# Kernel tuning notes

Measured on AMD Instinct MI355X. Metric: run time of the kernel, lower is better.

## Reference

```python
"""Two layers of a bidirectional hybrid encoder trunk with parallel gated token mixers.

Each layer:
  x <- x + RMSNorm_post( W_out( sum_i sigmoid(gate_i(h)) * P_i(branch_i) ) ),  h = RMSNorm_pre(x)
  x <- x + RMSNorm_post( ConvGatedMLP( RMSNorm_pre(x) ) )
Branches (all read h through ONE combined input projection):
  A: grouped-query attention, per-head RMS q/k norm, 2-D axial rotary over the token grid,
     bidirectional, swept in 128-query blocks.
  B: multi-scale centred average pooling (windows 2/4/8/16 per channel group) minus identity,
     per-group linear map, per-channel scale.
  C: 2-D neighbourhood attention over the grid (8 x 16 clamped window, gathered keys/values),
     learned per-head relative-offset bias.
Input  x: (BATCH, SEQ, D_MODEL) float32.  Output: (BATCH, SEQ, D_MODEL).
"""
import jax, jax.numpy as jnp
from jax import lax
import numpy as np

D_MODEL = 1024
BATCH = 16
SEQ = 2048
DEPTH = 2

GRID_W = 64
HEAD_DIM = 64
A_HEADS = 8
A_KV_HEADS = 2
A_GROUPS = A_HEADS // A_KV_HEADS
Q_BLOCK = 128
ROPE_THETA = 10000.0
POOL_WINDOWS = (2, 4, 8, 16)
POOL_GROUP = 128
POOL_WIDTH = POOL_GROUP * len(POOL_WINDOWS)
C_HEADS = 8
NA_ROWS = 8
NA_COLS = 16
A_Q = A_HEADS * HEAD_DIM
A_KV = A_KV_HEADS * HEAD_DIM
C_W = C_HEADS * HEAD_DIM
N_BRANCH = 3
BRANCH_WIDTH = 512
IN_WIDTHS = (A_Q, A_KV, A_KV, POOL_WIDTH, C_W, C_W, C_W, N_BRANCH * D_MODEL)
D_IN = sum(IN_WIDTHS)
D_FF = 2816
CONV_W = 3
EPS = 1e-6


def rmsnorm(x, g):
    xf = x.astype(jnp.float32)
    y = xf * lax.rsqrt(jnp.mean(xf * xf, axis=-1, keepdims=True) + EPS)
    return (y * g.astype(jnp.float32)).astype(x.dtype)


def rope_axis(x, pos):
    dim = x.shape[-1]
    half = dim // 2
    freqs = ROPE_THETA ** (-jnp.arange(0, dim, 2, dtype=jnp.float32) / dim)
    ang = pos.astype(jnp.float32)[:, None] * freqs[None, :]
    cos = jnp.cos(ang)[:, None, :]
    sin = jnp.sin(ang)[:, None, :]
    xf = x.astype(jnp.float32)
    x1, x2 = xf[..., :half], xf[..., half:]
    out = jnp.concatenate([x1 * cos - x2 * sin, x1 * sin + x2 * cos], axis=-1)
    return out.astype(x.dtype)


def rope_2d(x, row, col):
    half = x.shape[-1] // 2
    return jnp.concatenate([rope_axis(x[..., :half], row), rope_axis(x[..., half:], col)], axis=-1)


def global_axial_attention(q, k, v, gq, gk):
    B, S = q.shape[0], q.shape[1]
    t = jnp.arange(S)
    row, col = t // GRID_W, t % GRID_W
    q = rmsnorm(q.reshape(B, S, A_HEADS, HEAD_DIM), gq)
    k = rmsnorm(k.reshape(B, S, A_KV_HEADS, HEAD_DIM), gk)
    v = v.reshape(B, S, A_KV_HEADS, HEAD_DIM)
    q = rope_2d(q, row, col) * (HEAD_DIM ** -0.5)
    k = rope_2d(k, row, col)
    nb = S // Q_BLOCK
    qb = q.reshape(B, nb, Q_BLOCK, A_KV_HEADS, A_GROUPS, HEAD_DIM).transpose(1, 0, 2, 3, 4, 5)

    def block(qi):
        s = jnp.einsum('bqkgd,bskd->bkgqs', qi, k).astype(jnp.float32)
        p = jax.nn.softmax(s, axis=-1)
        return jnp.einsum('bkgqs,bskd->bqkgd', p.astype(v.dtype), v)

    o = lax.map(block, qb)
    return o.transpose(1, 0, 2, 3, 4, 5).reshape(B, S, A_Q)


def pool_mixer(u, w_pool, pool_scale):
    B, S = u.shape[0], u.shape[1]
    uf = u.astype(jnp.float32)
    cs = jnp.concatenate([jnp.zeros((B, 1, POOL_WIDTH), jnp.float32), jnp.cumsum(uf, axis=1)], axis=1)
    t = jnp.arange(S)
    outs = []
    for g, w in enumerate(POOL_WINDOWS):
        sl = slice(g * POOL_GROUP, (g + 1) * POOL_GROUP)
        lo = jnp.clip(t - w // 2, 0, S)
        hi = jnp.clip(t + w - w // 2, 0, S)
        csg = cs[..., sl]
        mean = (csg[:, hi] - csg[:, lo]) / (hi - lo).astype(jnp.float32)[None, :, None]
        diff = (mean - uf[..., sl]).astype(u.dtype)
        outs.append(jnp.einsum('bsc,cd->bsd', diff, w_pool[g]))
    return jnp.concatenate(outs, axis=-1) * pool_scale


def neighbourhood_attention(q, k, v, rpb):
    B, S = q.shape[0], q.shape[1]
    rows = S // GRID_W
    win_r = min(NA_ROWS, rows)
    qg = q.reshape(B, rows, GRID_W, C_HEADS, HEAD_DIM) * (HEAD_DIM ** -0.5)
    kg = k.reshape(B, rows, GRID_W, C_HEADS, HEAD_DIM)
    vg = v.reshape(B, rows, GRID_W, C_HEADS, HEAD_DIM)
    col = jnp.arange(GRID_W)
    col_start = jnp.clip(col - NA_COLS // 2, 0, GRID_W - NA_COLS)
    col_idx = col_start[:, None] + jnp.arange(NA_COLS)[None, :]
    dc = col_idx - col[:, None] + (NA_COLS - 1)

    def row_block(args):
        r, q_row = args
        rs = jnp.clip(r - win_r // 2, 0, rows - win_r)
        k_rows = lax.dynamic_slice_in_dim(kg, rs, win_r, axis=1)
        v_rows = lax.dynamic_slice_in_dim(vg, rs, win_r, axis=1)
        k_nb = k_rows[:, :, col_idx]
        v_nb = v_rows[:, :, col_idx]
        dr = rs + jnp.arange(win_r) - r + (NA_ROWS - 1)
        bias = rpb[:, dr[None, :, None], dc[:, None, :]]
        s = jnp.einsum('bqhd,brqjhd->bhqrj', q_row, k_nb).astype(jnp.float32)
        s = s + bias.astype(jnp.float32)[None]
        p = jax.nn.softmax(s.reshape(B, C_HEADS, GRID_W, win_r * NA_COLS), axis=-1)
        p = p.reshape(B, C_HEADS, GRID_W, win_r, NA_COLS).astype(v.dtype)
        return jnp.einsum('bhqrj,brqjhd->bqhd', p, v_nb)

    o = lax.map(row_block, (jnp.arange(rows), qg.transpose(1, 0, 2, 3, 4)))
    return o.transpose(1, 0, 2, 3, 4).reshape(B, S, C_W)


def conv_gated_mlp(h, w_up, conv_w, conv_b, w_down):
    up = jnp.einsum('bsd,df->bsf', h, w_up)
    pad = jnp.pad(up, ((0, 0), (1, 1), (0, 0)))
    up = pad[:, :-2] * conv_w[0] + pad[:, 1:-1] * conv_w[1] + pad[:, 2:] * conv_w[2] + conv_b
    val, gate = up[..., :D_FF], up[..., D_FF:]
    return jnp.einsum('bsf,fd->bsd', jax.nn.gelu(gate, approximate=True) * val, w_down)


def setup_inputs(seed: int = 0) -> dict:
    key = jax.random.key(seed)
    ks = jax.random.split(key, 20)
    n = lambda k, shape, s: jax.random.normal(k, shape, jnp.float32) * s
    L, D = DEPTH, D_MODEL
    return {
        "x": n(ks[0], (BATCH, SEQ, D), 1.0),
        "norm_mix_pre": 1.0 + n(ks[1], (L, D), 0.1),
        "norm_mix_post": 1.0 + n(ks[2], (L, D), 0.1),
        "norm_ffn_pre": 1.0 + n(ks[3], (L, D), 0.1),
        "norm_ffn_post": 1.0 + n(ks[4], (L, D), 0.1),
        "w_in": n(ks[5], (L, D, D_IN), D ** -0.5),
        "b_gate": n(ks[6], (L, N_BRANCH * D), 0.1),
        "qk_norm_q": 1.0 + n(ks[7], (L, HEAD_DIM), 0.1),
        "qk_norm_k": 1.0 + n(ks[8], (L, HEAD_DIM), 0.1),
        "w_pool": n(ks[9], (L, len(POOL_WINDOWS), POOL_GROUP, POOL_GROUP), POOL_GROUP ** -0.5),
        "pool_scale": 1.0 + n(ks[10], (L, POOL_WIDTH), 0.1),
        "rpb": n(ks[11], (L, C_HEADS, 2 * NA_ROWS - 1, 2 * NA_COLS - 1), 0.5),
        "w_branch": n(ks[12], (L, N_BRANCH, BRANCH_WIDTH, D), BRANCH_WIDTH ** -0.5),
        "w_out": n(ks[13], (L, D, D), D ** -0.5),
        "w_up": n(ks[14], (L, D, 2 * D_FF), D ** -0.5),
        "conv_w": n(ks[15], (L, CONV_W, 2 * D_FF), CONV_W ** -0.5),
        "conv_b": n(ks[16], (L, 2 * D_FF), 0.01),
        "w_down": n(ks[17], (L, D_FF, D), D_FF ** -0.5),
    }


def reference(x, norm_mix_pre, norm_mix_post, norm_ffn_pre, norm_ffn_post, w_in, b_gate,
              qk_norm_q, qk_norm_k, w_pool, pool_scale, rpb, w_branch, w_out,
              w_up, conv_w, conv_b, w_down):
    B, S = x.shape[0], x.shape[1]
    splits = [int(s) for s in np.cumsum(IN_WIDTHS)[:-1]]
    for l in range(DEPTH):
        h = rmsnorm(x, norm_mix_pre[l])
        proj = jnp.einsum('bsd,de->bse', h, w_in[l])
        qa, ka, va, pu, qc, kc, vc, gl = jnp.split(proj, splits, axis=-1)
        ya = global_axial_attention(qa, ka, va, qk_norm_q[l], qk_norm_k[l])
        yb = pool_mixer(pu, w_pool[l], pool_scale[l])
        yc = neighbourhood_attention(qc, kc, vc, rpb[l])
        ys = jnp.stack([ya, yb, yc], axis=2)
        z = jnp.einsum('bsnc,ncd->bsnd', ys, w_branch[l])
        gates = jax.nn.sigmoid(gl + b_gate[l]).reshape(B, S, N_BRANCH, D_MODEL)
        merged = jnp.sum(gates * z, axis=2)
        mix = jnp.einsum('bsd,de->bse', merged, w_out[l])
        x = x + rmsnorm(mix, norm_mix_post[l])
        h = rmsnorm(x, norm_ffn_pre[l])
        f = conv_gated_mlp(h, w_up[l], conv_w[l], conv_b[l], w_down[l])
        x = x + rmsnorm(f, norm_ffn_post[l])
    return x
```

## Files before the change

### kernel.hip

```cpp
#include <hip/hip_runtime.h>
#include <hip/hip_cooperative_groups.h>
#include <cstdio>
#include <cstdint>
namespace cg = cooperative_groups;

namespace pg8 {
#define PG8_LAS __attribute__((address_space(3)))
typedef unsigned short bf16_t;
typedef short bf16x8 __attribute__((ext_vector_type(8)));
typedef float f32x4 __attribute__((ext_vector_type(4)));
typedef unsigned u32x4 __attribute__((ext_vector_type(4)));
constexpr int BM = 256, BK = 64, HALF = 128, HTB = HALF * BK * 2, STAGE_BYTES = 8 * HTB, NXCD = 8, WGM = 8;

__host__ __device__ __forceinline__ int lds_byte(int r, int c) { const int st = (r >> 4) * 2 + (c >> 5), rr = r & 15, cc = c & 31, ob = rr * 64 + cc * 2; return st * 1024 + (ob ^ (((ob >> 9) & 1) << 5)); }
__host__ __device__ __forceinline__ void stage_rc(int b, int& R, int& C) { const int st = b / 1024, sb = b % 1024, swz = sb ^ (((sb >> 9) & 1) << 5); R = (st >> 1) * 16 + swz / 64; C = (st & 1) * 32 + (swz % 64) / 2; }
__host__ __device__ __forceinline__ int perm32(int rho) { const int n = rho >> 4, i = rho & 15; return 8 * (i >> 2) + 4 * n + (i & 3); }

struct Unit { int pm, pn, n; size_t aoff, boff; };
struct Gemm { const bf16_t* A; const bf16_t* Bt; int lda, ldb, K; };

__device__ __forceinline__ void tile_of(int L, int nM, int nN, int& pm, int& pn) {
    const int nwg = nM * nN; int wgid = L; { const int q = nwg / NXCD, r = nwg % NXCD, xcd = wgid % NXCD, off = wgid / NXCD; wgid = (xcd < r ? xcd * (q + 1) : r * (q + 1) + (xcd - r) * q) + off; }
    const int nig = WGM * nN, gid = wgid / nig, fm = gid * WGM, gsz = (nM - fm) < WGM ? (nM - fm) : WGM;
    pm = fm + ((wgid % nig) % gsz); pn = (wgid % nig) / gsz;
// ... 91 lines not shown
            PG8_WAIT_L(8); PG8_BAR; PG8_WAIT_L(0); PG8_MMA(0, 0, At, B0); PG8_BAR; PG8_SCHED;
            PG8_LDB(B1, 1, 1); PG8_STAGE(PG8_SB(1, 0), b3, voffB);
            PG8_BAR; PG8_WAIT_L(0); PG8_MMA(0, 1, At, B1); PG8_BAR;
            PG8_LDA(At, 1, 1); PG8_STAGE(PG8_SA(1, 0), a3, voffA);
            PG8_BAR; PG8_WAIT_L(0); PG8_MMA(1, 0, At, B0); PG8_BAR; PG8_SCHED;
            PG8_STAGE(PG8_SB(1, 1), b3 + hstepB, voffB);
            PG8_WAIT_V(6); PG8_BAR; PG8_MMA(1, 1, At, B1); PG8_BAR;
            }
        }
        if constexpr (ALIGN_EPI) { if (wr == 0) PG8_BAR; }
        if constexpr (!Epi::AFTER_DRAIN) { E(acc, cur, wr, wc, fr, fq); S.done(cur); }
        if (!has_next) break;
#pragma unroll
        for (int a = 0; a < 2; ++a)
#pragma unroll
            for (int b = 0; b < 2; ++b)
#pragma unroll
                for (int m = 0; m < 4; ++m)
#pragma unroll
                    for (int n = 0; n < 2; ++n) acc[a][b][m][n] = (f32x4){0.f, 0.f, 0.f, 0.f};
        cur = nxt; cA = nA; cB = nB; ++ui;
        if constexpr (ALIGN_EPI) { if (wr == 1) PG8_BAR; }
    }
    PG8_WAIT_V(0);
    if constexpr (!ALIGN_EPI) { if (wr == 0) PG8_BAR; }
    PG8_BAR;
    if constexpr (Epi::AFTER_DRAIN) { E.fused(acc, cur, wr, wc, fr, fq, lds, wid, lane); S.done(cur); }
#undef PG8_SA
#undef PG8_SB
#undef PG8_STAGE
#undef PG8_LDA
#undef PG8_LDB
#undef PG8_MMA
#undef PG8_WAIT_V
#undef PG8_WAIT_L
#undef PG8_BAR
#undef PG8_SCHED
}
}

typedef unsigned short bf16_t;
typedef short bf16x8 __attribute__((ext_vector_type(8)));
typedef float f32x4 __attribute__((ext_vector_type(4)));
typedef float f32x16 __attribute__((ext_vector_type(16)));
typedef unsigned u32x4 __attribute__((ext_vector_type(4)));
typedef unsigned u32x2 __attribute__((ext_vector_type(2)));
#define LAS __attribute__((address_space(3)))

constexpr int NTOK = 32768, DM = 1024, SEQ = 2048, DIN = 5888, DFF = 2816, DUP = 5632;
constexpr int C_KA = 512, C_VA = 640, C_POOL = 768, C_QC = 1280, C_KC = 1792, C_VC = 2304, C_GATE = 2816;
constexpr float EPS = 1e-6f, LOG2E = 1.4426950408889634f;
constexpr size_t MiB = (size_t)1 << 20;
constexpr size_t WS_W = 1 * MiB;
constexpr size_t WS_XN = 68 * MiB;
constexpr size_t WS_BIG = 132 * MiB;
constexpr size_t WS_VAT = 500 * MiB;
constexpr size_t WS_END = 508 * MiB;
constexpr size_t OW_IN = 0, OW_BR = 12058624, OW_OUT = 15204352, OW_UP = 17301504, OW_DN = 28835840, OW_POOL = 34603008;
constexpr int LDS_BYTES = 131072 + 1024;

__device__ __forceinline__ float bf2f(unsigned v) { return __uint_as_float(v << 16); }
__device__ __forceinline__ float bflo(unsigned u) { return __uint_as_float(u << 16); }
__device__ __forceinline__ float bfhi(unsigned u) { return __uint_as_float(u & 0xffff0000u); }
__device__ __forceinline__ unsigned pk2(float lo, float hi) { return pg8::cvt_pk_bf16(lo, hi); }
__device__ __forceinline__ float wave_sum(float v) {
#pragma unroll
    for (int o = 1; o < 64; o <<= 1) v += __shfl_xor(v, o);
    return v;
}
__device__ __forceinline__ float wave_max(float v) {
#pragma unroll
    for (int o = 1; o < 64; o <<= 1) v = fmaxf(v, __shfl_xor(v, o));
    return v;
}

struct EpiPlain {
    static constexpr bool PERM = true, AFTER_DRAIN = false;
    bf16_t* O; int ldc;
    __device__ __forceinline__ void operator()(const f32x4 (&acc)[2][2][4][2], const pg8::Unit& u, int wr, int wc, int fr, int fq) const {
        const int row0 = u.pm * 256 + wr * 64 + fr, col0 = u.pn * 256 + wc * 32 + 8 * fq;
#pragma unroll
        for (int ai = 0; ai < 2; ++ai)
#pragma unroll
            for (int m = 0; m < 4; ++m) { bf16_t* rowp = O + (size_t)(row0 + ai * 128 + m * 16) * ldc + col0;
#pragma unroll
                for (int bj = 0; bj < 2; ++bj) { const f32x4 v0 = acc[ai][bj][m][0], v1 = acc[ai][bj][m][1];
                    u32x4 w; w.x = pk2(v0[0], v0[1]); w.y = pk2(v0[2], v0[3]); w.z = pk2(v1[0], v1[1]); w.w = pk2(v1[2], v1[3]);
                    *(u32x4*)(rowp + bj * 128) = w; } }
    }
};
struct EpiProj {
    static constexpr bool PERM = true, AFTER_DRAIN = false;
    bf16_t* O; const float* bgate;
    __device__ __forceinline__ void operator()(const f32x4 (&acc)[2][2][4][2], const pg8::Unit& u, int wr, int wc, int fr, int fq) const {
        const int row0 = u.pm * 256 + wr * 64 + fr, col0 = u.pn * 256 + wc * 32 + 8 * fq;
        const bool gate = (u.pn >= 11);
        f32x4 bv[2][2];
#pragma unroll
        for (int bj = 0; bj < 2; ++bj)
#pragma unroll
            for (int n = 0; n < 2; ++n) bv[bj][n] = gate ? *(const f32x4*)(bgate + (col0 - C_GATE) + bj * 128 + 4 * n) : (f32x4){0.f, 0.f, 0.f, 0.f};
#pragma unroll
        for (int ai = 0; ai < 2; ++ai)
#pragma unroll
            for (int m = 0; m < 4; ++m) { bf16_t* rowp = O + (size_t)(row0 + ai * 128 + m * 16) * DIN + col0;
#pragma unroll
                for (int bj = 0; bj < 2; ++bj) { f32x4 v0 = acc[ai][bj][m][0], v1 = acc[ai][bj][m][1];
                    if (gate) {
#pragma unroll
                        for (int j = 0; j < 4; ++j) { v0[j] = __builtin_amdgcn_rcpf(1.f + __expf(-(v0[j] + bv[bj][0][j]))); v1[j] = __builtin_amdgcn_rcpf(1.f + __expf(-(v1[j] + bv[bj][1][j]))); }
                    }
                    u32x4 w; w.x = pk2(v0[0], v0[1]); w.y = pk2(v0[2], v0[3]); w.z = pk2(v1[0], v1[1]); w.w = pk2(v1[2], v1[3]);
                    *(u32x4*)(rowp + bj * 128) = w; } }
    }
};
struct EpiBranch {
    static constexpr bool PERM = true, AFTER_DRAIN = false;
    const bf16_t* P; bf16_t* MG;
    __device__ __forceinline__ void operator()(const f32x4 (&acc)[2][2][4][2], const pg8::Unit& u, int wr, int wc, int fr, int fq) const {
        const int row0 = u.pm * 256 + wr * 64 + fr, col0 = u.pn * 256 + wc * 32 + 8 * fq;
#pragma unroll
        for (int ai = 0; ai < 2; ++ai)
#pragma unroll
            for (int m = 0; m < 4; ++m) { const size_t r = (size_t)(row0 + ai * 128 + m * 16);
#pragma unroll
                for (int bj = 0; bj < 2; ++bj) { const int c = col0 + bj * 128;
                    const u32x4 gt = *(const u32x4*)(P + r * DIN + C_GATE + u.n * 1024 + c);
                    const f32x4 a0 = acc[ai][bj][m][0], a1 = acc[ai][bj][m][1];
                    float v[8];
                    v[0] = a0[0] * bflo(gt.x); v[1] = a0[1] * bfhi(gt.x); v[2] = a0[2] * bflo(gt.y); v[3] = a0[3] * bfhi(gt.y);
                    v[4] = a1[0] * bflo(gt.z); v[5] = a1[1] * bfhi(gt.z); v[6] = a1[2] * bflo(gt.w); v[7] = a1[3] * bfhi(gt.w);
                    bf16_t* mp = MG + r * DM + c;
                    if (u.n > 0) { const u32x4 od = *(const u32x4*)mp;
                        v[0] += bflo(od.x); v[1] += bfhi(od.x); v[2] += bflo(od.y); v[3] += bfhi(od.y); v[4] += bflo(od.z); v[5] += bfhi(od.z); v[6] += bflo(od.w); v[7] += bfhi(od.w); }
                    u32x4 w; w.x = pk2(v[0], v[1]); w.y = pk2(v[2], v[3]); w.z = pk2(v[4], v[5]); w.w = pk2(v[6], v[7]);
                    *(u32x4*)mp = w; } }
    }
};
struct BranchSched {
    int G, c;
    __device__ __forceinline__ bool next(int i, pg8::Unit& u) const {
        const int t = i / 3, n = i - 3 * t; const long L = (long)t * G + c; if (L >= 512) return false;
        pg8::tile_of((int)L, 128, 4, u.pm, u.pn); u.n = n;
        const int colA = (n == 0) ? 0 : (n == 1 ? C_POOL : C_QC);
        u.aoff = ((size_t)u.pm * 256 * DIN + colA) * 2; u.boff = ((size_t)(n * 1024 + u.pn * 256) * 512) * 2; return true;
    }
    __device__ __forceinline__ void a_ready(const pg8::Unit&) const {}
    __device__ __forceinline__ void done(const pg8::Unit&) const {}
};
struct EpiUp {
    static constexpr bool PERM = true, AFTER_DRAIN = false;
    bf16_t* O; bf16_t* HALO;
    __device__ __forceinline__ void operator()(const f32x4 (&acc)[2][2][4][2], const pg8::Unit& u, int wr, int wc, int fr, int fq) const {
        const int row0 = u.pm * 256 + wr * 64 + fr, col0 = u.pn * 256 + wc * 32 + 8 * fq;
        const bool val = (u.pn < 11);
#pragma unroll
        for (int ai = 0; ai < 2; ++ai)
#pragma unroll
            for (int m = 0; m < 4; ++m) { bf16_t* rowp = O + (size_t)(row0 + ai * 128 + m * 16) * DUP + col0;
#pragma unroll
                for (int bj = 0; bj < 2; ++bj) { const f32x4 v0 = acc[ai][bj][m][0], v1 = acc[ai][bj][m][1];
                    u32x4 w; w.x = pk2(v0[0], v0[1]); w.y = pk2(v0[2], v0[3]); w.z = pk2(v1[0], v1[1]); w.w = pk2(v1[2], v1[3]);
                    *(u32x4*)(rowp + bj * 128) = w;
                    if (val && m == 0 && fr == 0)  *(u32x4*)(HALO + ((size_t)((u.pm * 4 + ai * 2 + wr) * 2 + 0)) * DFF + col0 + bj * 128) = w;
                    if (val && m == 3 && fr == 15) *(u32x4*)(HALO + ((size_t)((u.pm * 4 + ai * 2 + wr) * 2 + 1)) * DFF + col0 + bj * 128) = w; } }
    }
};

struct Ctx {
    const float* in[18]; float* out; unsigned char* ws; unsigned char* lds; int G;
};

__device__ __forceinline__ void transpose_item(const float* W, int K, int N, bf16_t* WT, float* scr, int item, int lane) {
    const int nblk = N / 32, kb = item / nblk, nb = item % nblk, k0 = 64 * kb, n0 = 32 * nb;
#pragma unroll 8
    for (int i = 0; i < 32; ++i) { const int kk = 2 * i + (lane >> 5); scr[kk * 33 + (lane & 31)] = W[(size_t)(k0 + kk) * N + n0 + (lane & 31)]; }
    asm volatile("s_waitcnt lgkmcnt(0)" ::: "memory");
    const int c = lane & 7;
#pragma unroll
    for (int j = 0; j < 4; ++j) { const int n = (lane >> 3) + 8 * j; const float* s = scr + (8 * c) * 33 + n;
        u32x4 o; o.x = pk2(s[0 * 33], s[1 * 33]); o.y = pk2(s[2 * 33], s[3 * 33]); o.z = pk2(s[4 * 33], s[5 * 33]); o.w = pk2(s[6 * 33], s[7 * 33]);
        *(u32x4*)(WT + (size_t)(n0 + n) * K + k0 + 8 * c) = o; }
    asm volatile("s_waitcnt lgkmcnt(0)" ::: "memory");
}
__device__ __forceinline__ void norm_row(const float* xrow, const float* g, bf16_t* orow, int lane) {
    const f32x4* xr = (const f32x4*)xrow + lane; const f32x4* gr = (const f32x4*)g + lane;
    f32x4 v[4]; float s = 0.f;
#pragma unroll
    for (int j = 0; j < 4; ++j) { v[j] = xr[64 * j]; s += (v[j].x * v[j].x + v[j].y * v[j].y) + (v[j].z * v[j].z + v[j].w * v[j].w); }
    const float rs = rsqrtf(wave_sum(s) * (1.f / DM) + EPS);
    u32x2* o8 = (u32x2*)orow + lane;
#pragma unroll
    for (int j = 0; j < 4; ++j) { const f32x4 gg = gr[64 * j]; u32x2 w; w.x = pk2(v[j].x * rs * gg.x, v[j].y * rs * gg.y); w.y = pk2(v[j].z * rs * gg.z, v[j].w * rs * gg.w); o8[64 * j] = w; }
}
__device__ __forceinline__ void resnorm_row(const bf16_t* src, const float* xin, const float* gpost, float* xo, const float* gnext, bf16_t* xn, int lane) {
    const u32x2* sr = (const u32x2*)src + lane; const f32x4* xr = (const f32x4*)xin + lane; const f32x4* gp = (const f32x4*)gpost + lane;
    f32x4 v[4]; float s = 0.f;
#pragma unroll
    for (int j = 0; j < 4; ++j) { const u32x2 w = sr[64 * j]; v[j] = (f32x4){bflo(w.x), bfhi(w.x), bflo(w.y), bfhi(w.y)}; s += (v[j].x * v[j].x + v[j].y * v[j].y) + (v[j].z * v[j].z + v[j].w * v[j].w); }
    const float rs = rsqrtf(wave_sum(s) * (1.f / DM) + EPS);
    float s2 = 0.f;
#pragma unroll
    for (int j = 0; j < 4; ++j) { const f32x4 gg = gp[64 * j], xx = xr[64 * j]; v[j] = xx + v[j] * rs * gg; s2 += (v[j].x * v[j].x + v[j].y * v[j].y) + (v[j].z * v[j].z + v[j].w * v[j].w); }
    f32x4* xw = (f32x4*)xo + lane;
#pragma unroll
    for (int j = 0; j < 4; ++j) xw[64 * j] = v[j];
    if (gnext) {
        const float rs2 = rsqrtf(wave_sum(s2) * (1.f / DM) + EPS);
        const f32x4* gn = (const f32x4*)gnext + lane; u32x2* o8 = (u32x2*)xn + lane;
#pragma unroll
        for (int j = 0; j < 4; ++j) { const f32x4 gg = gn[64 * j]; u32x2 w; w.x = pk2(v[j].x * rs2 * gg.x, v[j].y * rs2 * gg.y); w.y = pk2(v[j].z * rs2 * gg.z, v[j].w * rs2 * gg.w); o8[64 * j] = w; }
    }
}
__device__ __forceinline__ void p0_prologue(const Ctx& C) {
    int tid_ = threadIdx.x; asm volatile("" : "+v"(tid_)); const int tid = tid_, lane = tid & 63, wave = __builtin_amdgcn_readfirstlane(tid >> 6); (void)tid; (void)lane; (void)wave;
    bf16_t* Wb = (bf16_t*)(C.ws + WS_W);
    float* scr = (float*)(C.lds + wave * 16384);
    const int gw = blockIdx.x * 8 + wave, NGW = C.G * 8;
    constexpr int I_IN = 16 * 184, I_BR = 8 * 32, I_OUT = 16 * 32, I_UP = 16 * 176, I_DN = 44 * 32, I_L = I_IN + 3 * I_BR + I_OUT + I_UP + I_DN;
    for (int it = gw; it < 2 * I_L; it += NGW) {
        const int l = it / I_L; int r = it - l * I_L;
        if (r < I_IN) { transpose_item(C.in[5] + (size_t)l * 1024 * DIN, 1024, DIN, Wb + OW_IN + (size_t)l * DIN * 1024, scr, r, lane); continue; } r -= I_IN;
        if (r < 3 * I_BR) { const int n = r / I_BR; transpose_item(C.in[12] + (size_t)(l * 3 + n) * 512 * 1024, 512, 1024, Wb + OW_BR + (size_t)(l * 3 + n) * 1024 * 512, scr, r - n * I_BR, lane); continue; } r -= 3 * I_BR;
        if (r < I_OUT) { transpose_item(C.in[13] + (size_t)l * 1024 * 1024, 1024, 1024, Wb + OW_OUT + (size_t)l * 1024 * 1024, scr, r, lane); continue; } r -= I_OUT;
        if (r < I_UP) { transpose_item(C.in[14] + (size_t)l * 1024 * DUP, 1024, DUP, Wb + OW_UP + (size_t)l * DUP * 1024, scr, r, lane); continue; } r -= I_UP;
        transpose_item(C.in[17] + (size_t)l * DFF * 1024, DFF, 1024, Wb + OW_DN + (size_t)l * 1024 * DFF, scr, r, lane);
    }
    for (int idx = blockIdx.x * 512 + tid; idx < 2 * 512 * 512; idx += C.G * 512) {
        const int l = idx >> 18, n = (idx >> 9) & 511, k = idx & 511, g = n >> 7;
        float v = 0.f;
        if ((k >> 7) == g) v = C.in[9][((size_t)(l * 4 + g) * 128 + (k & 127)) * 128 + (n & 127)] * C.in[10][l * 512 + n];
        Wb[OW_POOL + idx] = (bf16_t)(pk2(v, 0.f) & 0xffffu);
    }
    bf16_t* XN = (bf16_t*)(C.ws + WS_XN);
    for (int m = gw; m < NTOK; m += NGW) norm_row(C.in[0] + (size_t)m * DM, C.in[1], XN + (size_t)m * DM, lane);
}

__device__ __forceinline__ void p2_prep(const Ctx& C, int l) {
    bf16_t* P = (bf16_t*)(C.ws + WS_BIG);
    bf16_t* DIFF = (bf16_t*)(C.ws + WS_XN);
    bf16_t* VCT = (bf16_t*)(C.ws + WS_XN + 32 * MiB);
    bf16_t* VAT = (bf16_t*)(C.ws + WS_VAT);
    bf16_t* T1 = (bf16_t*)C.lds;
    bf16_t* T2 = (bf16_t*)(C.lds + 17408);
    const float* gq = C.in[7] + l * 64; const float* gk = C.in[8] + l * 64;
    int tid_ = threadIdx.x; asm volatile("" : "+v"(tid_)); const int tid = tid_, lane = tid & 63, wave = __builtin_amdgcn_readfirstlane(tid >> 6); (void)tid; (void)lane; (void)wave;
    const int w = wave;
    const float gql = gq[lane], gkl = gk[lane];
    const float freq = __builtin_amdgcn_exp2f(-13.287712379549449f * (float)(lane & 15) * (1.f / 16.f));
    for (int u = blockIdx.x; u < NTOK / 64; u += C.G) {
        const int tok0 = u * 64, b = tok0 >> 11, s0 = tok0 & 2047;
        for (int i = tid; i < 64 * 16; i += 512) { const int r = i >> 4, c = i & 15; *(u32x4*)(T1 + r * 136 + 8 * c) = *(const u32x4*)(P + (size_t)(tok0 + r) * DIN + C_VA + 8 * c); }
        for (int i = tid; i < 64 * 64; i += 512) { const int r = i >> 6, c = i & 63; *(u32x4*)(T2 + r * 520 + 8 * c) = *(const u32x4*)(P + (size_t)(tok0 + r) * DIN + C_VC + 8 * c); }
        for (int tt = 0; tt < 8; ++tt) {
            const int tok = tok0 + w * 8 + tt, t = tok & 2047;
            const float pos = (float)((lane < 32) ? (t >> 6) : (t & 63));
            const float ang = pos * freq; const float cs = __cosf(ang), sn = __sinf(ang);
            bf16_t* row = P + (size_t)tok * DIN;
            float xv[10];
#pragma unroll
            for (int hh = 0; hh < 10; ++hh) xv[hh] = bf2f(row[hh * 64 + lane]);
#pragma unroll
            for (int hh = 0; hh < 10; ++hh) {
                const float x = xv[hh];
                const float rs = rsqrtf(wave_sum(x * x) * (1.f / 64.f) + EPS);
                const float y = x * rs * (hh < 8 ? gql : gkl);
                const float pr = __shfl_xor(y, 16);
                float o = y * cs + ((lane & 16) ? pr : -pr) * sn;
                if (hh < 8) o *= 0.125f * LOG2E;
                row[hh * 64 + lane] = (bf16_t)(pk2(o, 0.f) & 0xffffu);
            }
        }
        for (int j = 0; j < 8; ++j) {
            const int item = tid + 512 * j, tk = item >> 6, ch8 = item & 63, g = ch8 >> 4, hw = 1 << g;
            const int t = s0 + tk; int lo = t - hw; if (lo < 0) lo = 0; int hi = t + hw; if (hi > SEQ) hi = SEQ;
            const bf16_t* base = P + (size_t)(b * SEQ) * DIN + C_POOL + 8 * ch8;
            float sum[8];
#pragma unroll
            for (int e = 0; e < 8; ++e) sum[e] = 0.f;
            for (int r = lo; r < hi; ++r) { const u32x4 v = *(const u32x4*)(base + (size_t)r * DIN);
                sum[0] += bflo(v.x); sum[1] += bfhi(v.x); sum[2] += bflo(v.y); sum[3] += bfhi(v.y); sum[4] += bflo(v.z); sum[5] += bfhi(v.z); sum[6] += bflo(v.w); sum[7] += bfhi(v.w); }
            const float inv = 1.f / (float)(hi - lo);
            const u32x4 sv = *(const u32x4*)(base + (size_t)t * DIN);
            u32x4 o; o.x = pk2(sum[0] * inv - bflo(sv.x), sum[1] * inv - bfhi(sv.x)); o.y = pk2(sum[2] * inv - bflo(sv.y), sum[3] * inv - bfhi(sv.y));
            o.z = pk2(sum[4] * inv - bflo(sv.z), sum[5] * inv - bfhi(sv.z)); o.w = pk2(sum[6] * inv - bflo(sv.w), sum[7] * inv - bfhi(sv.w));
            *(u32x4*)(DIFF + (size_t)(tok0 + tk) * 512 + 8 * ch8) = o;
        }
        __syncthreads();
        { const int rw = tid >> 2, seg = tid & 3; unsigned pkd[8];
#pragma unroll
          for (int k = 0; k < 8; ++k) pkd[k] = (unsigned)T1[(seg * 16 + 2 * k) * 136 + rw] | ((unsigned)T1[(seg * 16 + 2 * k + 1) * 136 + rw] << 16);
          bf16_t* dst = VAT + ((size_t)(b * 128 + rw)) * SEQ + s0 + seg * 16;
          *(u32x4*)dst = (u32x4){pkd[0], pkd[1], pkd[2], pkd[3]}; *(u32x4*)(dst + 8) = (u32x4){pkd[4], pkd[5], pkd[6], pkd[7]}; }
        { bf16_t* dst = VCT + ((size_t)(b * 512 + tid)) * SEQ + s0;
#pragma unroll
          for (int q4 = 0; q4 < 8; ++q4) { unsigned pkd[4];
#pragma unroll
            for (int k = 0; k < 4; ++k) pkd[k] = (unsigned)T2[(q4 * 8 + 2 * k) * 520 + tid] | ((unsigned)T2[(q4 * 8 + 2 * k + 1) * 520 + tid] << 16);
            *(u32x4*)(dst + q4 * 8) = (u32x4){pkd[0], pkd[1], pkd[2], pkd[3]}; } }
        __syncthreads();
    }
}

__device__ __forceinline__ void p3_attn(const Ctx& C, int l) {
    bf16_t* P = (bf16_t*)(C.ws + WS_BIG);
    const bf16_t* VAT = (const bf16_t*)(C.ws + WS_VAT);
    int tid_ = threadIdx.x; asm volatile("" : "+v"(tid_)); const int tid = tid_, lane = tid & 63, wave = __builtin_amdgcn_readfirstlane(tid >> 6); (void)tid; (void)lane; (void)wave;
    const int w = wave, hi = lane >> 5, l32 = lane & 31;
    const float Mb = 8.f * LOG2E * wave_max(fabsf(C.in[7][l * 64 + lane])) * wave_max(fabsf(C.in[8][l * 64 + lane]));
    const int pm = (l32 & ~12) | ((l32 & 4) << 1) | ((l32 & 8) >> 1);
    bf16_t* Ks = (bf16_t*)C.lds;
    bf16_t* Vs = Ks + 2 * 64 * 72;
    const int sr = tid >> 3, sc = tid & 7;
    for (int u = blockIdx.x; u < 1024; u += C.G) {
        const int b = u >> 6, h = (u >> 3) & 7, qb = u & 7, kvh = h >> 2;
        bf16_t* Qrow = P + (size_t)(b * SEQ + qb * 256 + w * 32 + l32) * DIN + h * 64;
        bf16x8 qf[4];
#pragma unroll
        for (int ks = 0; ks < 4; ++ks) qf[ks] = *(const bf16x8*)(Qrow + 16 * ks + 8 * hi);
        const bf16_t* Kg = P + (size_t)(b * SEQ + sr) * DIN + C_KA + kvh * 64 + 8 * sc;
        const bf16_t* Vg = VAT + (size_t)((b * 2 + kvh) * 64 + sr) * SEQ + 8 * sc;
        f32x16 O0, O1;
#pragma unroll
        for (int i = 0; i < 16; ++i) { O0[i] = 0.f; O1[i] = 0.f; }
        float lsum = 0.f;
        u32x4 kreg = *(const u32x4*)Kg, vreg = *(const u32x4*)Vg;
        __syncthreads();
        *(u32x4*)(Ks + sr * 72 + 8 * sc) = kreg; *(u32x4*)(Vs + sr * 72 + 8 * sc) = vreg;
        __syncthreads();
        for (int t = 0; t < 32; ++t) {
            const int buf = t & 1;
            if (t + 1 < 32) { kreg = *(const u32x4*)(Kg + (size_t)(t + 1) * 64 * DIN); vreg = *(const u32x4*)(Vg + (t + 1) * 64); }
            const bf16_t* Kb = Ks + buf * 64 * 72; const bf16_t* Vb = Vs + buf * 64 * 72;
            f32x16 S0, S1;
#pragma unroll
            for (int i = 0; i < 16; ++i) { S0[i] = 0.f; S1[i] = 0.f; }
#pragma unroll
            for (int ks = 0; ks < 4; ++ks) {
                const bf16x8 k0 = *(const bf16x8*)(Kb + pm * 72 + 16 * ks + 8 * hi);
                const bf16x8 k1 = *(const bf16x8*)(Kb + (32 + pm) * 72 + 16 * ks + 8 * hi);
                S0 = __builtin_amdgcn_mfma_f32_32x32x16_bf16(k0, qf[ks], S0, 0, 0, 0);
                S1 = __builtin_amdgcn_mfma_f32_32x32x16_bf16(k1, qf[ks], S1, 0, 0, 0);
            }
            float ls = 0.f;
#pragma unroll
            for (int i = 0; i < 16; ++i) { S0[i] = __builtin_amdgcn_exp2f(S0[i] - Mb); S1[i] = __builtin_amdgcn_exp2f(S1[i] - Mb); ls += S0[i] + S1[i]; }
            lsum += ls;
            bf16x8 p[4];
            { u32x4 a; a.x = pk2(S0[0], S0[1]); a.y = pk2(S0[2], S0[3]); a.z = pk2(S0[4], S0[5]); a.w = pk2(S0[6], S0[7]); p[0] = __builtin_bit_cast(bf16x8, a); }
            { u32x4 a; a.x = pk2(S0[8], S0[9]); a.y = pk2(S0[10], S0[11]); a.z = pk2(S0[12], S0[13]); a.w = pk2(S0[14], S0[15]); p[1] = __builtin_bit_cast(bf16x8, a); }
            { u32x4 a; a.x = pk2(S1[0], S1[1]); a.y = pk2(S1[2], S1[3]); a.z = pk2(S1[4], S1[5]); a.w = pk2(S1[6], S1[7]); p[2] = __builtin_bit_cast(bf16x8, a); }
            { u32x4 a; a.x = pk2(S1[8], S1[9]); a.y = pk2(S1[10], S1[11]); a.z = pk2(S1[12], S1[13]); a.w = pk2(S1[14], S1[15]); p[3] = __builtin_bit_cast(bf16x8, a); }
#pragma unroll
            for (int jj = 0; jj < 4; ++jj) {
                const bf16x8 v0 = *(const bf16x8*)(Vb + l32 * 72 + 16 * jj + 8 * hi);
                const bf16x8 v1 = *(const bf16x8*)(Vb + (32 + l32) * 72 + 16 * jj + 8 * hi);
                O0 = __builtin_amdgcn_mfma_f32_32x32x16_bf16(v0, p[jj], O0, 0, 0, 0);
                O1 = __builtin_amdgcn_mfma_f32_32x32x16_bf16(v1, p[jj], O1, 0, 0, 0);
            }
            if (t + 1 < 32) { *(u32x4*)(Ks + (buf ^ 1) * 64 * 72 + sr * 72 + 8 * sc) = kreg; *(u32x4*)(Vs + (buf ^ 1) * 64 * 72 + sr * 72 + 8 * sc) = vreg; }
            __syncthreads();
        }
        const float inv = 1.f / (lsum + __shfl_xor(lsum, 32));
#pragma unroll
        for (int i4 = 0; i4 < 4; ++i4) {
            u32x2 a; a.x = pk2(O0[4 * i4] * inv, O0[4 * i4 + 1] * inv); a.y = pk2(O0[4 * i4 + 2] * inv, O0[4 * i4 + 3] * inv);
            *(u32x2*)(Qrow + 8 * i4 + 4 * hi) = a;
            u32x2 c; c.x = pk2(O1[4 * i4] * inv, O1[4 * i4 + 1] * inv); c.y = pk2(O1[4 * i4 + 2] * inv, O1[4 * i4 + 3] * inv);
            *(u32x2*)(Qrow + 32 + 8 * i4 + 4 * hi) = c;
        }
    }
}

__device__ __forceinline__ void p3_natten(const Ctx& C, int l) {
    bf16_t* P = (bf16_t*)(C.ws + WS_BIG);
    const bf16_t* VCT = (const bf16_t*)(C.ws + WS_XN + 32 * MiB);
    int tid_ = threadIdx.x; asm volatile("" : "+v"(tid_)); const int tid = tid_, lane = tid & 63, wave = __builtin_amdgcn_readfirstlane(tid >> 6); (void)tid; (void)lane; (void)wave;
    const int h = wave, q = lane & 15, Qr = lane >> 4;
    const float* rpb = C.in[11] + (size_t)(l * 8 + h) * 15 * 31;
    for (int u = blockIdx.x; u < 2048; u += C.G) {
        const int b = u >> 7, r = (u >> 2) & 31, cgp = u & 3, c0 = cgp * 16;
        int kc0 = c0 - 8; kc0 = kc0 < 0 ? 0 : (kc0 > 32 ? 32 : kc0);
        int rs = r - 4; rs = rs < 0 ? 0 : (rs > 24 ? 24 : rs);
        const int c = c0 + q; int cs = c - 8; cs = cs < 0 ? 0 : (cs > 48 ? 48 : cs);
        bf16_t* qrow = P + (size_t)(b * SEQ + r * 64 + c) * DIN + C_QC + h * 64;
        const bf16x8 q0 = *(const bf16x8*)(qrow + 8 * Qr), q1 = *(const bf16x8*)(qrow + 32 + 8 * Qr);
        const int kcolA = 8 * (q >> 2) + (q & 3);
        f32x4 S[8][2];
#pragma unroll
        for (int rr = 0; rr < 8; ++rr) {
#pragma unroll
            for (int a = 0; a < 2; ++a) {
                const bf16_t* kp = P + (size_t)(b * SEQ + (rs + rr) * 64 + kc0 + kcolA + 4 * a) * DIN + C_KC + h * 64 + 8 * Qr;
                const bf16x8 k0 = *(const bf16x8*)kp, k1 = *(const bf16x8*)(kp + 32);
                f32x4 s = {0.f, 0.f, 0.f, 0.f};
                s = __builtin_amdgcn_mfma_f32_16x16x32_bf16(k0, q0, s, 0, 0, 0);
                s = __builtin_amdgcn_mfma_f32_16x16x32_bf16(k1, q1, s, 0, 0, 0);
                S[rr][a] = s;
            }
        }
        float mx = -3.0e38f;
#pragma unroll
        for (int rr = 0; rr < 8; ++rr)
#pragma unroll
            for (int a = 0; a < 2; ++a)
#pragma unroll
                for (int i = 0; i < 4; ++i) {
                    const int kc = kc0 + 8 * Qr + 4 * a + i;
                    const bool ok = (kc >= cs) && (kc < cs + 16);
                    const int dc = ok ? (kc - c + 15) : 0;
                    const float bias = rpb[(rs + rr - r + 7) * 31 + dc];
                    const float s = ok ? (S[rr][a][i] * 0.125f + bias) : -3.0e38f;
                    S[rr][a][i] = s; mx = fmaxf(mx, s);
                }
        mx = fmaxf(mx, __shfl_xor(mx, 16)); mx = fmaxf(mx, __shfl_xor(mx, 32));
        float sum = 0.f;
#pragma unroll
        for (int rr = 0; rr < 8; ++rr)
#pragma unroll
            for (int a = 0; a < 2; ++a)
#pragma unroll
                for (int i = 0; i < 4; ++i) { const float pv = __expf(S[rr][a][i] - mx); S[rr][a][i] = pv; sum += pv; }
        sum += __shfl_xor(sum, 16); sum += __shfl_xor(sum, 32);
        const float inv = 1.f / sum;
        f32x4 O[4];
#pragma unroll
        for (int d = 0; d < 4; ++d) O[d] = (f32x4){0.f, 0.f, 0.f, 0.f};
        const bf16_t* vbase = VCT + (size_t)((b * 8 + h) * 64 + q) * SEQ + kc0 + 8 * Qr;
#pragma unroll
        for (int rr = 0; rr < 8; ++rr) {
            u32x4 pa; pa.x = pk2(S[rr][0][0], S[rr][0][1]); pa.y = pk2(S[rr][0][2], S[rr][0][3]); pa.z = pk2(S[rr][1][0], S[rr][1][1]); pa.w = pk2(S[rr][1][2], S[rr][1][3]);
            const bf16x8 pb = __builtin_bit_cast(bf16x8, pa);
#pragma unroll
            for (int d = 0; d < 4; ++d) {
                const bf16x8 vv = *(const bf16x8*)(vbase + (size_t)(16 * d) * SEQ + (rs + rr) * 64);
                O[d] = __builtin_amdgcn_mfma_f32_16x16x32_bf16(vv, pb, O[d], 0, 0, 0);
            }
        }
#pragma unroll
        for (int d = 0; d < 4; ++d) { u32x2 o; o.x = pk2(O[d][0] * inv, O[d][1] * inv); o.y = pk2(O[d][2] * inv, O[d][3] * inv); *(u32x2*)(qrow + 16 * d + 4 * Qr) = o; }
    }
}

__device__ __forceinline__ void unpack8(const u32x4 v, float* f) { f[0] = bflo(v.x); f[1] = bfhi(v.x); f[2] = bflo(v.y); f[3] = bfhi(v.y); f[4] = bflo(v.z); f[5] = bfhi(v.z); f[6] = bflo(v.w); f[7] = bfhi(v.w); }
__device__ __forceinline__ void p8_convact(const Ctx& C, int l) {
    bf16_t* UP = (bf16_t*)(C.ws + WS_BIG);
    const bf16_t* HALO = (const bf16_t*)(C.ws + WS_VAT);
    const float* cw = C.in[15] + (size_t)l * 3 * DUP; const float* cb = C.in[16] + (size_t)l * DUP;
    int tid_ = threadIdx.x; asm volatile("" : "+v"(tid_)); const int tid = tid_, lane = tid & 63, wave = __builtin_amdgcn_readfirstlane(tid >> 6); (void)tid; (void)lane; (void)wave;
    const u32x4 zero = {0u, 0u, 0u, 0u};
    for (int it = blockIdx.x * 512 + tid; it < 512 * 352; it += C.G * 512) {
        const int ch = it / 352, ct = it - ch * 352, f = 8 * ct, row0 = ch * 64;
        float w0v[8], w1v[8], w2v[8], bvv[8], w0g[8], w1g[8], w2g[8], bgg[8];
#pragma unroll
        for (int e = 0; e < 8; ++e) { w0v[e] = cw[f + e]; w1v[e] = cw[DUP + f + e]; w2v[e] = cw[2 * DUP + f + e]; bvv[e] = cb[f + e];
            w0g[e] = cw[DFF + f + e]; w1g[e] = cw[DUP + DFF + f + e]; w2g[e] = cw[2 * DUP + DFF + f + e]; bgg[e] = cb[DFF + f + e]; }
        bf16_t* vp = UP + (size_t)row0 * DUP + f; const bf16_t* gp = vp + DFF;
        const bool first = (row0 & 2047) == 0, last = ((row0 + 64) & 2047) == 0;
        u32x4 pv = first ? zero : *(const u32x4*)(HALO + (size_t)((ch - 1) * 2 + 1) * DFF + f);
        u32x4 pg = first ? zero : *(const u32x4*)(gp - DUP);
        u32x4 cv = *(const u32x4*)vp, cgt = *(const u32x4*)gp;
        for (int r4 = 0; r4 < 64; r4 += 4) {
            u32x4 nv[4], ng[4];
#pragma unroll
            for (int k = 0; k < 4; ++k) {
                const int r = r4 + k + 1;
                if (r < 64) { nv[k] = *(const u32x4*)(vp + (size_t)r * DUP); ng[k] = *(const u32x4*)(gp + (size_t)r * DUP); }
                else { nv[k] = last ? zero : *(const u32x4*)(HALO + (size_t)((ch + 1) * 2) * DFF + f); ng[k] = last ? zero : *(const u32x4*)(gp + (size_t)64 * DUP); }
            }
#pragma unroll
            for (int k = 0; k < 4; ++k) {
                float a[8], bq[8], c[8], ga[8], gb[8], gc[8];
                unpack8(pv, a); unpack8(cv, bq); unpack8(nv[k], c); unpack8(pg, ga); unpack8(cgt, gb); unpack8(ng[k], gc);
                float o[8];
#pragma unroll
                for (int e = 0; e < 8; ++e) {
                    const float val = a[e] * w0v[e] + bq[e] * w1v[e] + c[e] * w2v[e] + bvv[e];
                    const float x = ga[e] * w0g[e] + gb[e] * w1g[e] + gc[e] * w2g[e] + bgg[e];
                    const float t2 = 1.5957691216057308f * (x + 0.044715f * x * x * x);
                    const float ge = x * __builtin_amdgcn_rcpf(1.f + __expf(-t2));
                    o[e] = ge * val;
                }
                u32x4 ov; ov.x = pk2(o[0], o[1]); ov.y = pk2(o[2], o[3]); ov.z = pk2(o[4], o[5]); ov.w = pk2(o[6], o[7]);
                *(u32x4*)(vp + (size_t)(r4 + k) * DUP) = ov;
                pv = cv; pg = cgt; cv = nv[k]; cgt = ng[k];
            }
        }
    }
}

#ifndef GEMM_MASK
#define GEMM_MASK 63
#endif
#define GEMM_CALL1 if ((GEMM_MASK >> 0) & 1)
#define GEMM_CALL2 if ((GEMM_MASK >> 1) & 1)
#define GEMM_CALL3 if ((GEMM_MASK >> 2) & 1)
#define GEMM_CALL4 if ((GEMM_MASK >> 3) & 1)
#define GEMM_CALL5 if ((GEMM_MASK >> 4) & 1)
#define GEMM_CALL6 if ((GEMM_MASK >> 5) & 1)
struct Args { const float* in[18]; float* out; unsigned char* ws; int ph_lo, ph_hi; };
constexpr int N_PHASES = 21;

__global__ void __launch_bounds__(512, 2) fwd_mega(Args args) {
    extern __shared__ __attribute__((aligned(16))) unsigned char lds[];
    cg::grid_group grid = cg::this_grid();
    Ctx C;
#pragma unroll
    for (int i = 0; i < 18; ++i) C.in[i] = args.in[i];
    C.out = args.out; C.ws = args.ws; C.lds = lds; C.G = gridDim.x;
    PG8_LAS unsigned char* ldsg = (PG8_LAS unsigned char*)lds;
    bf16_t* Wb = (bf16_t*)(C.ws + WS_W);
    bf16_t* XN = (bf16_t*)(C.ws + WS_XN);
    bf16_t* BIG = (bf16_t*)(C.ws + WS_BIG);
    for (int ph = args.ph_lo; ph < args.ph_hi; ++ph) {
        if (ph == 0) {
#ifndef NO_P0
 p0_prologue(C);
#endif
 }
        else {
            const int l = (ph - 1) / 10, k = (ph - 1) % 10;
            if (k == 0) {
                __syncthreads();
                pg8::Gemm g{XN, Wb + OW_IN + (size_t)l * DIN * 1024, 1024, 1024, 1024};
                pg8::StdSched S{128, 23, C.G, (int)blockIdx.x, (size_t)256 * 1024 * 2, (size_t)256 * 1024 * 2};
                EpiProj E{BIG, C.in[6] + l * 3072};
                GEMM_CALL1 pg8::gemm_phase<EpiProj, pg8::StdSched, true, true>(ldsg, g, S, E);
            } else if (k == 1) {
                __syncthreads();
#ifndef NO_P2
                p2_prep(C, l);
#endif
            } else if (k == 2) {
                __syncthreads();
#ifndef NO_ATT
                p3_attn(C, l);
#endif
#ifndef NO_NAT
                p3_natten(C, l);
#endif
                __syncthreads();
                pg8::Gemm g{(const bf16_t*)(C.ws + WS_XN), Wb + OW_POOL + (size_t)l * 512 * 512, 512, 512, 512};
                pg8::StdSched S{128, 2, C.G, (int)blockIdx.x, (size_t)256 * 512 * 2, (size_t)256 * 512 * 2};
                EpiPlain E{BIG + C_POOL, DIN};
                GEMM_CALL2 pg8::gemm_phase<EpiPlain, pg8::StdSched, true, true>(ldsg, g, S, E);
            } else if (k == 3) {
                __syncthreads();
                pg8::Gemm g{BIG, Wb + OW_BR + (size_t)l * 3 * 1024 * 512, DIN, 512, 512};
                BranchSched S{C.G, (int)blockIdx.x};
                EpiBranch E{BIG, XN};
                GEMM_CALL3 pg8::gemm_phase<EpiBranch, BranchSched, true, true>(ldsg, g, S, E);
            } else if (k == 4) {
                __syncthreads();
                pg8::Gemm g{XN, Wb + OW_OUT + (size_t)l * 1024 * 1024, 1024, 1024, 1024};
                pg8::StdSched S{128, 4, C.G, (int)blockIdx.x, (size_t)256 * 1024 * 2, (size_t)256 * 1024 * 2};
                EpiPlain E{BIG, DM};
                GEMM_CALL4 pg8::gemm_phase<EpiPlain, pg8::StdSched, true, true>(ldsg, g, S, E);
            } else if (k == 5) {
                int tid_ = threadIdx.x; asm volatile("" : "+v"(tid_)); const int lane = tid_ & 63, gw = blockIdx.x * 8 + __builtin_amdgcn_readfirstlane(tid_ >> 6), NGW = C.G * 8;
                const float* xin = (l == 0) ? C.in[0] : C.out;
                for (int m = gw; m < NTOK; m += NGW)
                    resnorm_row(BIG + (size_t)m * DM, xin + (size_t)m * DM, C.in[2] + l * DM, C.out + (size_t)m * DM, C.in[3] + l * DM, XN + (size_t)m * DM, lane);
            } else if (k == 6) {
                __syncthreads();
                pg8::Gemm g{XN, Wb + OW_UP + (size_t)l * DUP * 1024, 1024, 1024, 1024};
                pg8::StdSched S{128, 22, C.G, (int)blockIdx.x, (size_t)256 * 1024 * 2, (size_t)256 * 1024 * 2};
                EpiUp E{BIG, (bf16_t*)(C.ws + WS_VAT)};
                GEMM_CALL5 pg8::gemm_phase<EpiUp, pg8::StdSched, true, true>(ldsg, g, S, E);
            } else if (k == 7) {
#ifndef NO_P8
                p8_convact(C, l);
#endif
            } else if (k == 8) {
                __syncthreads();
                pg8::Gemm g{BIG, Wb + OW_DN + (size_t)l * 1024 * DFF, DUP, DFF, DFF};
                pg8::StdSched S{128, 4, C.G, (int)blockIdx.x, (size_t)256 * DUP * 2, (size_t)256 * DFF * 2};
                EpiPlain E{XN, DM};
                GEMM_CALL6 pg8::gemm_phase<EpiPlain, pg8::StdSched, true, true>(ldsg, g, S, E);
            } else {
                int tid_ = threadIdx.x; asm volatile("" : "+v"(tid_)); const int lane = tid_ & 63, gw = blockIdx.x * 8 + __builtin_amdgcn_readfirstlane(tid_ >> 6), NGW = C.G * 8;
                const float* gnext = (l == 0) ? (C.in[1] + DM) : nullptr;
                for (int m = gw; m < NTOK; m += NGW)
                    resnorm_row(XN + (size_t)m * DM, C.out + (size_t)m * DM, C.in[4] + l * DM, C.out + (size_t)m * DM, gnext, XN + (size_t)m * DM, lane);
            }
        }
        if (ph + 1 < args.ph_hi) grid.sync();
    }
}

#ifndef MK_N_LAUNCHES
#define MK_N_LAUNCHES 1
#endif
extern "C" void kernel_launch(void* const* d_in, const int* in_sizes, int n_in, void* d_out, int out_size, void* d_ws, size_t ws_size, hipStream_t stream) {
    static int grid = 0;
    if (grid == 0) {
        if (n_in != 18 || out_size != NTOK * DM || ws_size < WS_END) { fprintf(stderr, "kernel_launch: unexpected shapes (n_in %d out %d ws %zu)\n", n_in, out_size, ws_size); grid = -1; return; }
        int dev = 0, cus = 0, per_cu = 0;
        hipGetDevice(&dev); hipDeviceGetAttribute(&cus, hipDeviceAttributeMultiprocessorCount, dev);
        if (hipFuncSetAttribute((const void*)fwd_mega, hipFuncAttributeMaxDynamicSharedMemorySize, LDS_BYTES) != hipSuccess) { fprintf(stderr, "kernel_launch: hipFuncSetAttribute failed\n"); grid = -1; return; }
        if (hipOccupancyMaxActiveBlocksPerMultiprocessor(&per_cu, (const void*)fwd_mega, 512, LDS_BYTES) != hipSuccess || per_cu < 1) { fprintf(stderr, "kernel_launch: occupancy query says %d\n", per_cu); per_cu = 1; }
        (void)hipGetLastError();
        grid = cus;
    }
    if (grid < 0) return;
    Args a{};
    for (int i = 0; i < 18; ++i) a.in[i] = (const float*)d_in[i];
    a.out = (float*)d_out; a.ws = (unsigned char*)d_ws;
    if (MK_N_LAUNCHES == 1) {
        a.ph_lo = 0; a.ph_hi = N_PHASES;
        void* kargs[] = {&a};
        hipError_t e = hipLaunchCooperativeKernel((const void*)fwd_mega, dim3(grid), dim3(512), kargs, LDS_BYTES, stream);
        if (e != hipSuccess) fprintf(stderr, "cooperative launch failed: %s (grid %d)\n", hipGetErrorString(e), grid);
    } else {
        for (int ph = 0; ph < N_PHASES; ++ph) { a.ph_lo = ph; a.ph_hi = ph + 1; hipLaunchKernelGGL(fwd_mega, dim3(grid), dim3(512), LDS_BYTES, stream, a); }
    }
}
```

Baseline: 4.715 ms.

## Replace cooperative grid sync with hierarchical per-XCD atomic barrier

Swaps grid.sync between phases (after the first) for a custom two-level barrier: blocks arrive on a per-XCD counter, one leader per XCD joins a top-level counter, and a generation word releases the waiters. Per-XCD block counts are discovered at runtime by polling, and a timeout escape is included. The aim is to cut the cost of grid-wide synchronisation in the persistent megakernel. The change also adds a memset of the workspace before each launch and compile-time-gated duplicate-work probes (DUP_ATT, DUP_NAT, DUP_P1), which are off by default. The timeout break risks silent incorrect synchronisation, and the extra memset adds launch overhead.

```diff
diff --git a/kernel.hip b/kernel.hip
--- a/kernel.hip
+++ b/kernel.hip
@@ -417,7 +417,7 @@
     }
 }
 
-__device__ __forceinline__ void p3_attn(const Ctx& C, int l) {
+__device__ __forceinline__ void p3_attn(const Ctx& C, int l, int dummy) {
     bf16_t* P = (bf16_t*)(C.ws + WS_BIG);
     const bf16_t* VAT = (const bf16_t*)(C.ws + WS_VAT);
     int tid_ = threadIdx.x; asm volatile("" : "+v"(tid_)); const int tid = tid_, lane = tid & 63, wave = __builtin_amdgcn_readfirstlane(tid >> 6); (void)tid; (void)lane; (void)wave;
@@ -477,17 +477,18 @@
             __syncthreads();
         }
         const float inv = 1.f / (lsum + __shfl_xor(lsum, 32));
+        bf16_t* Orow = dummy ? ((bf16_t*)C.out + ((size_t)(Qrow - P) & (size_t)0x3ffffc0)) : Qrow;
 #pragma unroll
         for (int i4 = 0; i4 < 4; ++i4) {
             u32x2 a; a.x = pk2(O0[4 * i4] * inv, O0[4 * i4 + 1] * inv); a.y = pk2(O0[4 * i4 + 2] * inv, O0[4 * i4 + 3] * inv);
-            *(u32x2*)(Qrow + 8 * i4 + 4 * hi) = a;
+            *(u32x2*)(Orow + 8 * i4 + 4 * hi) = a;
             u32x2 c; c.x = pk2(O1[4 * i4] * inv, O1[4 * i4 + 1] * inv); c.y = pk2(O1[4 * i4 + 2] * inv, O1[4 * i4 + 3] * inv);
-            *(u32x2*)(Qrow + 32 + 8 * i4 + 4 * hi) = c;
-        }
-    }
-}
-
-__device__ __forceinline__ void p3_natten(const Ctx& C, int l) {
+            *(u32x2*)(Orow + 32 + 8 * i4 + 4 * hi) = c;
+        }
+    }
+}
+
+__device__ __forceinline__ void p3_natten(const Ctx& C, int l, int dummy) {
     bf16_t* P = (bf16_t*)(C.ws + WS_BIG);
     const bf16_t* VCT = (const bf16_t*)(C.ws + WS_XN + 32 * MiB);
     int tid_ = threadIdx.x; asm volatile("" : "+v"(tid_)); const int tid = tid_, lane = tid & 63, wave = __builtin_amdgcn_readfirstlane(tid >> 6); (void)tid; (void)lane; (void)wave;
@@ -552,8 +553,9 @@
                 O[d] = __builtin_amdgcn_mfma_f32_16x16x32_bf16(vv, pb, O[d], 0, 0, 0);
             }
         }
-#pragma unroll
-        for (int d = 0; d < 4; ++d) { u32x2 o; o.x = pk2(O[d][0] * inv, O[d][1] * inv); o.y = pk2(O[d][2] * inv, O[d][3] * inv); *(u32x2*)(qrow + 16 * d + 4 * Qr) = o; }
+        bf16_t* orow = dummy ? ((bf16_t*)C.out + ((size_t)(qrow - P) & (size_t)0x3ffffc0)) : qrow;
+#pragma unroll
+        for (int d = 0; d < 4; ++d) { u32x2 o; o.x = pk2(O[d][0] * inv, O[d][1] * inv); o.y = pk2(O[d][2] * inv, O[d][3] * inv); *(u32x2*)(orow + 16 * d + 4 * Qr) = o; }
     }
 }
 
@@ -604,6 +606,74 @@
     }
 }
 
+#define XB_TMO      128
+#define XB_XCNT(j)  (256  + 64 * (j))
+#define XB_XSUB(j)  (1280 + 64 * (j))
+#define XB_XGEN(j)  (2304 + 64 * (j))
+#define XB_TOP      3328
+#define XB_TOPGEN   3392
+#define XCD_BAR_WORDS 3456
+#define XB_SPIN_CAP (1u << 18)
+
+__device__ __forceinline__ unsigned xb_ld(unsigned* p)              { return __hip_atomic_load(p, __ATOMIC_RELAXED, __HIP_MEMORY_SCOPE_AGENT); }
+__device__ __forceinline__ unsigned xb_add(unsigned* p, unsigned v) { return __hip_atomic_fetch_add(p, v, __ATOMIC_RELAXED, __HIP_MEMORY_SCOPE_AGENT); }
+__device__ __forceinline__ unsigned xb_xcc_id() { return (unsigned)__builtin_amdgcn_s_getreg((3 << 11) | 20) & 0xFu; }
+#define XB_SPIN(cond, bar) do { unsigned _sp = 0; while (cond) { __builtin_amdgcn_s_sleep(1); \
+    if ((++_sp & 255u) == 0u) { if (xb_ld(&(bar)[XB_TMO])) break; if (_sp > XB_SPIN_CAP) { atomicAdd(&(bar)[XB_TMO], 1u); break; } } } } while (0)
+
+struct XcdBarrier {
+    unsigned* bar; unsigned x;
+    volatile LAS unsigned* st;
+};
+
+__device__ __forceinline__ XcdBarrier xcd_barrier_post(unsigned* bar, volatile LAS unsigned* st) {
+    XcdBarrier b; b.bar = bar; b.x = xb_xcc_id(); b.st = st;
+    if (threadIdx.x == 0) (void)xb_add(&bar[XB_XCNT(b.x)], 1u);
+    return b;
+}
+__device__ __forceinline__ void xcd_barrier_complete(unsigned* bar, unsigned x, unsigned& nloc, unsigned& nx) {
+    const unsigned G = gridDim.x * gridDim.y * gridDim.z;
+    unsigned sum, cnt, mine, sp = 0u;
+    for (;;) {
+        sum = 0u; cnt = 0u; mine = 0u;
+#pragma unroll
+        for (unsigned j = 0; j < 16; ++j) { const unsigned c = xb_ld(&bar[XB_XCNT(j)]); sum += c; cnt += (c > 0u) ? 1u : 0u; mine = (j == x) ? c : mine; }
+        if (sum == G) break;
+        __builtin_amdgcn_s_sleep(1);
+        if ((++sp & 255u) == 0u) { if (xb_ld(&bar[XB_TMO])) break; if (sp > XB_SPIN_CAP) { atomicAdd(&bar[XB_TMO], 1u); break; } }
+    }
+    nloc = mine > 0u ? mine : 1u; nx = cnt > 0u ? cnt : 1u;
+}
+
+__device__ __forceinline__ void xcd_barrier(const XcdBarrier& b) {
+    asm volatile("s_waitcnt vmcnt(0)" ::: "memory");
+    __syncthreads();
+    if (threadIdx.x == 0) {
+        unsigned* bar = b.bar;
+        __builtin_amdgcn_s_waitcnt(0);
+        unsigned nloc = b.st[0], nx = b.st[1];
+        if (nloc == 0u) { xcd_barrier_complete(bar, b.x, nloc, nx); b.st[0] = nloc; b.st[1] = nx; }
+        const unsigned old = xb_add(&bar[XB_XSUB(b.x)], 1u);
+        const unsigned gen = old / nloc;
+        if (old + 1u == (gen + 1u) * nloc) {
+            __builtin_amdgcn_fence(__ATOMIC_RELEASE, "agent");
+            asm volatile("s_waitcnt vmcnt(0)" ::: "memory");
+            const unsigned og = xb_add(&bar[XB_TOP], 1u);
+            const unsigned tg = og / nx;
+            if (og + 1u == (tg + 1u) * nx) xb_add(&bar[XB_TOPGEN], 1u);
+            else XB_SPIN(xb_ld(&bar[XB_TOPGEN]) == tg, bar);
+            __builtin_amdgcn_fence(__ATOMIC_ACQUIRE, "agent");
+            xb_add(&bar[XB_XGEN(b.x)], 1u);
+            asm volatile("s_waitcnt vmcnt(0)" ::: "memory");
+        } else {
+            XB_SPIN(xb_ld(&bar[XB_XGEN(b.x)]) == gen, bar);
+            __builtin_amdgcn_fence(__ATOMIC_ACQUIRE, "agent");
+            asm volatile("s_waitcnt vmcnt(0)" ::: "memory");
+        }
+    }
+    __syncthreads();
+}
+
 #ifndef GEMM_MASK
 #define GEMM_MASK 63
 #endif
@@ -624,6 +694,10 @@
     for (int i = 0; i < 18; ++i) C.in[i] = args.in[i];
     C.out = args.out; C.ws = args.ws; C.lds = lds; C.G = gridDim.x;
     PG8_LAS unsigned char* ldsg = (PG8_LAS unsigned char*)lds;
+    volatile LAS unsigned* bst = (volatile LAS unsigned*)(ldsg + 131072);
+    if (threadIdx.x < 64) bst[threadIdx.x] = 0u;
+    __syncthreads();
+    XcdBarrier xbar = xcd_barrier_post((unsigned*)(args.ws + 4096 * 4), bst);
     bf16_t* Wb = (bf16_t*)(C.ws + WS_W);
     bf16_t* XN = (bf16_t*)(C.ws + WS_XN);
     bf16_t* BIG = (bf16_t*)(C.ws + WS_BIG);
@@ -641,6 +715,9 @@
                 pg8::StdSched S{128, 23, C.G, (int)blockIdx.x, (size_t)256 * 1024 * 2, (size_t)256 * 1024 * 2};
                 EpiProj E{BIG, C.in[6] + l * 3072};
                 GEMM_CALL1 pg8::gemm_phase<EpiProj, pg8::StdSched, true, true>(ldsg, g, S, E);
+#if defined(DUP_P1)
+                __syncthreads(); pg8::gemm_phase<EpiProj, pg8::StdSched, true, true>(ldsg, g, S, E);
+#endif
             } else if (k == 1) {
                 __syncthreads();
 #ifndef NO_P2
@@ -649,10 +726,16 @@
             } else if (k == 2) {
                 __syncthreads();
 #ifndef NO_ATT
-                p3_attn(C, l);
+                p3_attn(C, l, 0);
+#if defined(DUP_ATT)
+                if (l == 0) { __syncthreads(); p3_attn(C, l, 1); }
+#endif
 #endif
 #ifndef NO_NAT
-                p3_natten(C, l);
+                p3_natten(C, l, 0);
+#if defined(DUP_NAT)
+                if (l == 0) p3_natten(C, l, 1);
+#endif
 #endif
                 __syncthreads();
                 pg8::Gemm g{(const bf16_t*)(C.ws + WS_XN), Wb + OW_POOL + (size_t)l * 512 * 512, 512, 512, 512};
@@ -699,7 +782,7 @@
                     resnorm_row(XN + (size_t)m * DM, C.out + (size_t)m * DM, C.in[4] + l * DM, C.out + (size_t)m * DM, gnext, XN + (size_t)m * DM, lane);
             }
         }
-        if (ph + 1 < args.ph_hi) grid.sync();
+        if (ph + 1 < args.ph_hi) { if (ph == 0) grid.sync(); else xcd_barrier(xbar); }
     }
 }
 
@@ -718,6 +801,7 @@
         grid = cus;
     }
     if (grid < 0) return;
+    if (hipMemsetAsync(d_ws, 0, 1 << 20, stream) != hipSuccess) { fprintf(stderr, "kernel_launch: memset failed\n"); return; }
     Args a{};
     for (int i = 0; i < 18; ++i) a.in[i] = (const float*)d_in[i];
     a.out = (float*)d_out; a.ws = (unsigned char*)d_ws;
```

After: 4.260 ms. -9.7%, faster.
